# Kernel optimization log

Measured on AMD Instinct MI355X. Metric: run time of the kernel, lower is better.

The kernel has to match this reference:

```python
"""Hybrid bidirectional encoder trunk of DEPTH layers with parallel head groups (Hymba-style).

Each layer: x <- x + W_out( concat[ RMSNorm_A(A(h)) * silu(g_A), RMSNorm_B(B(h)) * silu(g_B) ] ),
with h = RMSNorm(x) and all q/k/v/gate columns from ONE combined input projection of h.
  A: grouped-query attention, per-head RMS-normalised q/k, 2-D axial rotary positions
     (row = t // GRID_W, col = t % GRID_W), dense bidirectional, swept in 128-query blocks.
  B: LongNet-style dilated sliding-window attention, centred (window, dilation) patterns
     (128,1), (512,4), (2048,16), keys gathered by stride, ALiBi distance penalty, the three
     pattern outputs merged per position weighted by their softmax denominators.
Final RMSNorm.
Inputs: x (BATCH, SEQ, D_MODEL) float32 plus stacked per-layer weights.
Output: (BATCH, SEQ, D_MODEL).
"""
import jax, jax.numpy as jnp
from jax import lax
import numpy as np

D_MODEL = 2048
BATCH = 2
SEQ = 8192
DEPTH = 4

HEAD_DIM = 128
A_HEADS = 8
A_KV_HEADS = 2
A_GROUP = A_HEADS // A_KV_HEADS
B_HEADS = 8
D_A = A_HEADS * HEAD_DIM
D_B = B_HEADS * HEAD_DIM
KV_DIM = A_KV_HEADS * HEAD_DIM
D_MIX = D_A + D_B
D_IN = 2 * D_A + 2 * KV_DIM + 4 * D_B
GRID_W = 64
AXIS_DIM = HEAD_DIM // 2
ROPE_THETA = 10000.0
Q_BLOCK = 128
DILATED_PATTERNS = ((128, 1), (512, 4), (2048, 16))
MAX_REACH = 1024
ALIBI_SLOPES = (2.0 ** -np.arange(1, B_HEADS + 1)).astype(np.float32)
SCALE = HEAD_DIM ** -0.5
EPS = 1e-6
NEG_INF = -1e30


def rms_norm(x, w):
    xf = x.astype(jnp.float32)
    y = xf * lax.rsqrt(jnp.mean(xf * xf, axis=-1, keepdims=True) + EPS)
    return (y * w.astype(jnp.float32)).astype(x.dtype)


def axial_rope_tables(T):
    rows = T // GRID_W
    row = jnp.broadcast_to(jnp.arange(rows, dtype=jnp.float32)[:, None], (rows, GRID_W)).reshape(-1)
    col = jnp.broadcast_to(jnp.arange(GRID_W, dtype=jnp.float32)[None, :], (rows, GRID_W)).reshape(-1)
    inv_freq = ROPE_THETA ** (-jnp.arange(0, AXIS_DIM, 2, dtype=jnp.float32) / AXIS_DIM)
    ang_r = row[:, None] * inv_freq[None, :]
    ang_c = col[:, None] * inv_freq[None, :]
    return (jnp.cos(ang_r), jnp.sin(ang_r), jnp.cos(ang_c), jnp.sin(ang_c))


def rotate_axis(x, cos, sin):
    x1, x2 = jnp.split(x, 2, axis=-1)
    return jnp.concatenate([x1 * cos - x2 * sin, x1 * sin + x2 * cos], axis=-1)


def apply_axial_rope(x, tables):
    cr, sr, cc, sc = tables
    xf = x.astype(jnp.float32)
    out = jnp.concatenate([rotate_axis(xf[..., :AXIS_DIM], cr, sr),
                           rotate_axis(xf[..., AXIS_DIM:], cc, sc)], axis=-1)
    return out.astype(x.dtype)


def axial_gqa(q, k, v, q_gain, k_gain, tables):
    B_, T = q.shape[0], q.shape[1]
    nb = T // Q_BLOCK
    q = apply_axial_rope(rms_norm(q, q_gain).transpose(0, 2, 1, 3), tables)
    k = apply_axial_rope(rms_norm(k, k_gain).transpose(0, 2, 1, 3), tables)
    v = v.transpose(0, 2, 1, 3)
    qb = jnp.moveaxis(q.reshape(B_, A_KV_HEADS, A_GROUP, nb, Q_BLOCK, HEAD_DIM), 3, 0)

    def one_block(qblk):
        s = jnp.einsum('bkgqd,bksd->bkgqs', qblk, k, preferred_element_type=jnp.float32) * SCALE
        p = jax.nn.softmax(s, axis=-1).astype(v.dtype)
        return jnp.einsum('bkgqs,bksd->bkgqd', p, v)

    o = lax.map(one_block, qb)
    o = jnp.moveaxis(o, 0, 3).reshape(B_, A_HEADS, T, HEAD_DIM)
    return o.transpose(0, 2, 1, 3).reshape(B_, T, D_A)


def dilated_attention(q, k, v):
    B_, T = q.shape[0], q.shape[1]
    nb = T // Q_BLOCK
    q = q.transpose(0, 2, 1, 3)
    pad = ((0, 0), (0, 0), (MAX_REACH, MAX_REACH), (0, 0))
    kp = jnp.pad(k.transpose(0, 2, 1, 3), pad)
    vp = jnp.pad(v.transpose(0, 2, 1, 3), pad)
    span = Q_BLOCK + 2 * MAX_REACH
    qb = jnp.moveaxis(q.reshape(B_, B_HEADS, nb, Q_BLOCK, HEAD_DIM), 2, 0)

    patterns = []
    for w, d in DILATED_PATTERNS:
        n = w // (2 * d)
        offs = (np.arange(-n, n + 1) * d).astype(np.int32)
        idx = np.arange(Q_BLOCK, dtype=np.int32)[:, None] + MAX_REACH + offs[None, :]
        bias = -ALIBI_SLOPES[:, None, None] * np.abs(offs).astype(np.float32)[None, None, :]
        patterns.append((offs, idx, bias))

    def one_block(args):
        blk, qblk = args
        t0 = blk * Q_BLOCK
        kc = lax.dynamic_slice_in_dim(kp, t0, span, axis=2)
        vc = lax.dynamic_slice_in_dim(vp, t0, span, axis=2)
        outs, lses = [], []
        for offs, idx, bias in patterns:
            kg = kc[:, :, idx, :]
            vg = vc[:, :, idx, :]
            pos = t0 + jnp.arange(Q_BLOCK)[:, None] + offs[None, :]
            valid = (pos >= 0) & (pos < T)
            s = jnp.einsum('bhqd,bhqjd->bhqj', qblk, kg, preferred_element_type=jnp.float32) * SCALE + bias
            s = jnp.where(valid, s, NEG_INF)
            lse = jax.nn.logsumexp(s, axis=-1, keepdims=True)
            p = jnp.exp(s - lse).astype(vg.dtype)
            outs.append(jnp.einsum('bhqj,bhqjd->bhqd', p, vg, preferred_element_type=jnp.float32))
            lses.append(lse)
        wts = jax.nn.softmax(jnp.stack(lses, axis=0), axis=0)
        o = jnp.sum(wts * jnp.stack(outs, axis=0), axis=0)
        return o.astype(qblk.dtype)

    o = lax.map(one_block, (jnp.arange(nb), qb))
    o = jnp.moveaxis(o, 0, 2).reshape(B_, B_HEADS, T, HEAD_DIM)
    return o.transpose(0, 2, 1, 3).reshape(B_, T, D_B)


def setup_inputs(seed: int = 0) -> dict:
    key = jax.random.key(seed)
    ks = jax.random.split(key, 9)
    f32 = jnp.float32
    x = jax.random.normal(ks[0], (BATCH, SEQ, D_MODEL), f32)
    norm_w = 1.0 + 0.02 * jax.random.normal(ks[1], (DEPTH, D_MODEL), f32)
    w_in = jax.random.normal(ks[2], (DEPTH, D_MODEL, D_IN), f32) * D_MODEL ** -0.5
    q_norm_a = 1.0 + 0.02 * jax.random.normal(ks[3], (DEPTH, HEAD_DIM), f32)
    k_norm_a = 1.0 + 0.02 * jax.random.normal(ks[4], (DEPTH, HEAD_DIM), f32)
    out_norm_a = 1.0 + 0.02 * jax.random.normal(ks[5], (DEPTH, D_A), f32)
    out_norm_b = 1.0 + 0.02 * jax.random.normal(ks[6], (DEPTH, D_B), f32)
    w_out = jax.random.normal(ks[7], (DEPTH, D_MIX, D_MODEL), f32) * D_MIX ** -0.5
    final_norm = 1.0 + 0.02 * jax.random.normal(ks[8], (D_MODEL,), f32)
    return {'x': x, 'norm_w': norm_w, 'w_in': w_in, 'q_norm_a': q_norm_a, 'k_norm_a': k_norm_a,
            'out_norm_a': out_norm_a, 'out_norm_b': out_norm_b, 'w_out': w_out, 'final_norm': final_norm}


def reference(x, norm_w, w_in, q_norm_a, k_norm_a, out_norm_a, out_norm_b, w_out, final_norm):
    B_, T, _ = x.shape
    tables = axial_rope_tables(T)
    splits = [int(s) for s in np.cumsum([D_A, KV_DIM, KV_DIM, D_A, D_B, D_B, D_B])]
    for l in range(DEPTH):
        h = rms_norm(x, norm_w[l])
        proj = h @ w_in[l]
        q_a, k_a, v_a, g_a, q_b, k_b, v_b, g_b = jnp.split(proj, splits, axis=-1)
        y_a = axial_gqa(q_a.reshape(B_, T, A_HEADS, HEAD_DIM),
                        k_a.reshape(B_, T, A_KV_HEADS, HEAD_DIM),
                        v_a.reshape(B_, T, A_KV_HEADS, HEAD_DIM),
                        q_norm_a[l], k_norm_a[l], tables)
        y_b = dilated_attention(q_b.reshape(B_, T, B_HEADS, HEAD_DIM),
                                k_b.reshape(B_, T, B_HEADS, HEAD_DIM),
                                v_b.reshape(B_, T, B_HEADS, HEAD_DIM))
        y = jnp.concatenate([rms_norm(y_a, out_norm_a[l]) * jax.nn.silu(g_a),
                             rms_norm(y_b, out_norm_b[l]) * jax.nn.silu(g_b)], axis=-1)
        x = x + y @ w_out[l]
    return rms_norm(x, final_norm)
```

## Files before the change

kernel.hip:

```cpp
#include <hip/hip_runtime.h>
#include <hip/hip_bf16.h>
#include <hip/hip_cooperative_groups.h>
#include <cstdio>
#include <cstdint>
namespace cg = cooperative_groups;

#ifndef MK_DUP
#define MK_DUP 0
#endif
#define DUPREP(k) for (int rep_ = 0; rep_ < 1 + ((MK_DUP >> (k)) & 1); ++rep_)
#ifndef MK_PVPIPE
#define MK_PVPIPE 1
#endif
#ifndef MK_SGB
#define MK_SGB 0
#endif
#ifndef MK_PP
#define MK_PP 1
#endif
#ifndef MK_PROBE_V
#define MK_PROBE_V 0
#endif
#ifndef MK_ONE_LAUNCH
#define MK_ONE_LAUNCH 1
#endif

constexpr int BATCH = 2, T = 8192, DM = 2048, DEPTH = 4, HD = 128, DA = 1024, DB = 1024, DIN = 6656, M = BATCH * T;
constexpr int C_QA = 0, C_KA = 1024, C_VA = 1280, C_GA = 1536, C_QB = 2560, C_KB = 3584, C_VB = 4608, C_GB = 5632;
constexpr int H_QA = 0, H_KA = 8, H_VA = 10, H_GA = 12, H_QB = 20, H_KB = 28, H_VB = 36, H_GB = 44;
constexpr float EPS = 1e-6f;
__device__ __forceinline__ int otid() { int t = threadIdx.x; asm volatile("" : "+v"(t)); return t; }

namespace pg8 {
#define PG8_LAS __attribute__((address_space(3)))
typedef unsigned short bf16_t;
typedef short bf16x8 __attribute__((ext_vector_type(8)));
typedef float f32x4 __attribute__((ext_vector_type(4)));
typedef unsigned u32x4 __attribute__((ext_vector_type(4)));
constexpr int BM = 256, BK = 64, HALF = 128, HTB = HALF * BK * 2  , STAGE_BYTES = 8 * HTB, NXCD = 8, WGM = 8;

__host__ __device__ __forceinline__ int lds_byte(int r, int c) { const int st = (r >> 4) * 2 + (c >> 5), rr = r & 15, cc = c & 31, ob = rr * 64 + cc * 2; return st * 1024 + (ob ^ (((ob >> 9) & 1) << 5)); }
__host__ __device__ __forceinline__ void stage_rc(int b, int& R, int& C) { const int st = b / 1024, sb = b % 1024, swz = sb ^ (((sb >> 9) & 1) << 5); R = (st >> 1) * 16 + swz / 64; C = (st & 1) * 32 + (swz % 64) / 2; }
__host__ __device__ __forceinline__ int perm32(int rho) { const int n = rho >> 4, i = rho & 15; return 8 * (i >> 2) + 4 * n + (i & 3); }

struct Unit { int pm, pn; };
struct Gemm { const bf16_t* A; const bf16_t* Bt; int M, N, K; };

struct StaticOrder {
    int nM, nN, nwg, G, c;
    __host__ __device__ void init(int M, int N, int G_, int c_) { nM = M / BM; nN = N / BM; nwg = nM * nN; G = G_; c = c_; }
    __host__ __device__ bool next(int i, Unit& u) const {
        const long L = (long)i * G + c; if (L >= nwg) return false;
        int wgid = (int)L; { const int q = nwg / NXCD, r = nwg % NXCD, xcd = wgid % NXCD, off = wgid / NXCD; wgid = (xcd < r ? xcd * (q + 1) : r * (q + 1) + (xcd - r) * q) + off; }
        const int nig = WGM * nN, gid = wgid / nig, fm = gid * WGM, gsz = (nM - fm) < WGM ? (nM - fm) : WGM;
        u.pm = fm + ((wgid % nig) % gsz); u.pn = (wgid % nig) / gsz; return true;
    }
    __device__ __forceinline__ void a_ready(const Unit&) const {}
    __device__ __forceinline__ void done(const Unit&) const {}
};

__device__ __forceinline__ unsigned cvt_pk_bf16(float lo, float hi) { unsigned r; asm volatile("v_cvt_pk_bf16_f32 %0, %1, %2" : "=v"(r) : "v"(lo), "v"(hi)); return r; }
typedef float f32x2 __attribute__((ext_vector_type(2)));
__device__ __forceinline__ f32x2 gelu_pk(f32x2 v) {
    const f32x2 av = __builtin_elementwise_abs(v), d = av * 0.2316418882f + 1.0f;
    f32x2 t; t.x = __builtin_amdgcn_rcpf(d.x); t.y = __builtin_amdgcn_rcpf(d.y);
    f32x2 q = t * 0.5307027145f + (-0.7265760135f); q = q * t + 0.7107068705f; q = q * t + (-0.142248368f); q = q * t + 0.127414796f; q = q * t;
    const f32x2 s = (v * v) * (-0.72134752044f);
    f32x2 e; e.x = __builtin_amdgcn_exp2f(s.x); e.y = __builtin_amdgcn_exp2f(s.y);
    const f32x2 m = v * (q * e), r = v - m;
    f32x2 o; o.x = v.x < 0.f ? m.x : r.x; o.y = v.y < 0.f ? m.y : r.y; return o;
}

template <int ACT  > struct EpiBf16 {
    static constexpr bool PERM = true, AFTER_DRAIN = false; static_assert(ACT == 0 || ACT == 1, "EpiBf16: ACT is 0 (none) or 1 (gelu_pk)");
// ... 245 lines not shown
  for (int d0 = 0; d0 < 8; ++d0) { int cb = (d0 * 16 + hi * 8) * 2;
    bf16x8 b0 = *reinterpret_cast<const bf16x8*>((const char*)Ks + KSWZ(r32, cb));
    bf16x8 b1 = *reinterpret_cast<const bf16x8*>((const char*)Ks + KSWZ(32 + r32, cb));
    p0 = __builtin_amdgcn_mfma_f32_32x32x16_bf16(b0, qr[d0], p0, 0, 0, 0);
    p1 = __builtin_amdgcn_mfma_f32_32x32x16_bf16(b1, qr[d0], p1, 0, 0, 0); }
}
__device__ __forceinline__ int v_st(int k, int c) { const int kk = (k & ~0xC) | ((k & 4) << 1) | ((k & 8) >> 1); return ((kk >> 3) * 4 + (c >> 5)) * 512 + ((kk & 7) * 32 + (c & 31)) * 2; }
__device__ __forceinline__ int v_rd_base(int lane) { return ((lane & 3) << 3) | (((lane >> 2) & 3) << 6) | (((lane >> 4) & 1) << 5) | (((lane >> 5) & 1) << 8); }
constexpr int v_rd_off(int d0, int ks, int half) { return d0 * 512 + ks * 4096 + half * 2048; }
template <int OFF> __device__ __forceinline__ s16x4 tr_read(int vb) {
  s16x4 r; asm volatile("ds_read_b64_tr_b16 %0, %1 offset:%2" : "=&v"(r) : "v"(vb), "i"(OFF) : "memory"); return r;
}
template <int D0> __device__ __forceinline__ void pv_one(f32x16& od, int vb, bf16x8 pa0, bf16x8 pa1, bf16x8 pa2, bf16x8 pa3) {
  const s16x4 l0 = tr_read<v_rd_off(D0, 0, 0)>(vb), h0 = tr_read<v_rd_off(D0, 0, 1)>(vb), l1 = tr_read<v_rd_off(D0, 1, 0)>(vb), h1 = tr_read<v_rd_off(D0, 1, 1)>(vb);
  const s16x4 l2 = tr_read<v_rd_off(D0, 2, 0)>(vb), h2 = tr_read<v_rd_off(D0, 2, 1)>(vb), l3 = tr_read<v_rd_off(D0, 3, 0)>(vb), h3 = tr_read<v_rd_off(D0, 3, 1)>(vb);
  asm volatile("s_waitcnt lgkmcnt(0)" ::: "memory"); SBAR();
#define PK(L, H) (bf16x8){L[0], L[1], L[2], L[3], H[0], H[1], H[2], H[3]}
  od = __builtin_amdgcn_mfma_f32_32x32x16_bf16(pa0, PK(l0, h0), od, 0, 0, 0);
  od = __builtin_amdgcn_mfma_f32_32x32x16_bf16(pa1, PK(l1, h1), od, 0, 0, 0);
  od = __builtin_amdgcn_mfma_f32_32x32x16_bf16(pa2, PK(l2, h2), od, 0, 0, 0);
  od = __builtin_amdgcn_mfma_f32_32x32x16_bf16(pa3, PK(l3, h3), od, 0, 0, 0);
#undef PK
}
struct VFrag { s16x4 l0, h0, l1, h1, l2, h2, l3, h3; };
template <int D0> __device__ __forceinline__ void pv_rd(VFrag& f, int vb) {
  f.l0 = tr_read<v_rd_off(D0, 0, 0)>(vb); f.h0 = tr_read<v_rd_off(D0, 0, 1)>(vb); f.l1 = tr_read<v_rd_off(D0, 1, 0)>(vb); f.h1 = tr_read<v_rd_off(D0, 1, 1)>(vb);
  f.l2 = tr_read<v_rd_off(D0, 2, 0)>(vb); f.h2 = tr_read<v_rd_off(D0, 2, 1)>(vb); f.l3 = tr_read<v_rd_off(D0, 3, 0)>(vb); f.h3 = tr_read<v_rd_off(D0, 3, 1)>(vb);
}
__device__ __forceinline__ void pv_mm(f32x16& od, const VFrag& f, bf16x8 pa0, bf16x8 pa1, bf16x8 pa2, bf16x8 pa3) {
#define PK(L, H) (bf16x8){L[0], L[1], L[2], L[3], H[0], H[1], H[2], H[3]}
  od = __builtin_amdgcn_mfma_f32_32x32x16_bf16(pa0, PK(f.l0, f.h0), od, 0, 0, 0);
  od = __builtin_amdgcn_mfma_f32_32x32x16_bf16(pa1, PK(f.l1, f.h1), od, 0, 0, 0);
  od = __builtin_amdgcn_mfma_f32_32x32x16_bf16(pa2, PK(f.l2, f.h2), od, 0, 0, 0);
  od = __builtin_amdgcn_mfma_f32_32x32x16_bf16(pa3, PK(f.l3, f.h3), od, 0, 0, 0);
#undef PK
}
#define PV_WAIT(n) do { asm volatile("s_waitcnt lgkmcnt(" #n ")" ::: "memory"); SBAR(); } while (0)
__device__ __forceinline__ void pv_d0(f32x16* o, int vb, bf16x8 pa0, bf16x8 pa1, bf16x8 pa2, bf16x8 pa3) {
#if MK_PVPIPE
  VFrag fa, fb;
  pv_rd<0>(fa, vb); pv_rd<1>(fb, vb);
  PV_WAIT(8); pv_mm(o[0], fa, pa0, pa1, pa2, pa3); SBAR();
  pv_rd<2>(fa, vb);
  PV_WAIT(8); pv_mm(o[1], fb, pa0, pa1, pa2, pa3); SBAR();
  pv_rd<3>(fb, vb);
  PV_WAIT(8); pv_mm(o[2], fa, pa0, pa1, pa2, pa3); SBAR();
  PV_WAIT(0); pv_mm(o[3], fb, pa0, pa1, pa2, pa3);
#else
  pv_one<0>(o[0], vb, pa0, pa1, pa2, pa3); pv_one<1>(o[1], vb, pa0, pa1, pa2, pa3); pv_one<2>(o[2], vb, pa0, pa1, pa2, pa3); pv_one<3>(o[3], vb, pa0, pa1, pa2, pa3);
#endif
}
constexpr int crow0(int r) { return (r & 3) + 8 * (r >> 2); }
constexpr float LOG2E = 1.4426950408889634f;
__device__ __forceinline__ void partialSM_dil(f32x16& p0, f32x16& p1, float& m_reg, float& mn, float& alpha, float dq, float dlo, float dhi, float nslopeC) {
  constexpr float C = SCALE * LOG2E;
#pragma unroll
  for (int r = 0; r < 16; ++r) {
    const float d0 = dq + (float)crow0(r), d1 = d0 + 32.f;
    const float t0 = fmaf(p0[r], C, nslopeC * fabsf(d0)), t1 = fmaf(p1[r], C, nslopeC * fabsf(d1));
    p0[r] = (d0 >= dlo && d0 <= dhi) ? t0 : -1e30f;
    p1[r] = (d1 >= dlo && d1 <= dhi) ? t1 : -1e30f;
  }
  float pmax = p0[0];
#pragma unroll
  for (int r = 1; r < 16; ++r) pmax = fmaxf(pmax, p0[r]);
#pragma unroll
  for (int r = 0; r < 16; ++r) pmax = fmaxf(pmax, p1[r]);
  { auto rr = __builtin_amdgcn_permlane32_swap(__float_as_uint(pmax), __float_as_uint(pmax), false, false);
    pmax = fmaxf(__uint_as_float(rr[0]), __uint_as_float(rr[1])); }
  if (__builtin_expect(__all(pmax - m_reg <= THR * LOG2E), 1)) { mn = m_reg; alpha = 1.f; }
  else { mn = fmaxf(m_reg, pmax); alpha = __builtin_amdgcn_exp2f(m_reg - mn); m_reg = mn; }
#pragma unroll
  for (int r = 0; r < 16; ++r) { p0[r] = p0[r] - mn; p1[r] = p1[r] - mn; }
#pragma unroll
  for (int r = 0; r < 16; ++r) p0[r] = __builtin_amdgcn_exp2f(p0[r]);
}

template <bool DIL>
__device__ __forceinline__ void attn_body(const bf16* __restrict__ Qb, const bf16* __restrict__ Kh, const bf16* __restrict__ Vh, long qs, long ks,
                                          bf16* __restrict__ Ob, long os, float* __restrict__ lse_o, int lse_s, int i0, int nsub, float nslopeC, int seq, char* lds) {
  typedef __attribute__((address_space(3))) unsigned lds_u32;
  using St = Stage<bf16>;
  const int tid = otid(), wid = __builtin_amdgcn_readfirstlane(tid >> 6), lane = tid & 63, r32 = lane & 31, hi = lane >> 5;
  char* V_lds = lds + 4 * SHM_K; char* K_lds = lds;
  float* ws = (float*)(lds + 4 * SHM_K + 4 * SHM_V) + wid * 64; float* li_l = ws; float* al_l = ws + 32;
  float m_reg = -1e30f, l_reg = 0; f32x16 o[4] = {}; bf16x8 qr[8];
  const bf16* Qw = Qb + (long)(wid * QBLK + r32) * qs + hi * 8;
#pragma unroll
  for (int d0 = 0; d0 < 8; ++d0) qr[d0] = St::ld8(Qw + d0 * 16);
  const int vb0 = (int)(uintptr_t)V_lds + v_rd_base(lane);
  const int kb = DIL ? i0 - 64 : 0;
#define KROW(k) (DIL ? (long)min(max(kb + (k), 0), nsub - 1) : (long)(k))
  int krow[2], kcol[2], vrow[2], vcol[2];
#pragma unroll
  for (int i = 0; i < 2; ++i) { const int pc = 2 * wid + i;
    krow[i] = pc * 4 + (lane >> 4); kcol[i] = (((lane & 15) ^ (krow[i] & 7)) << 3);
    const int sub = pc * 2 + (lane >> 5), kk = ((sub >> 2) << 3) + ((lane & 31) >> 2);
    vrow[i] = (kk & ~0xC) | ((kk & 4) << 1) | ((kk & 8) >> 1); vcol[i] = ((sub & 3) << 5) + ((lane & 3) << 3); }
  unsigned kdo[2], vdo[2];
#pragma unroll
  for (int i = 0; i < 2; ++i) { kdo[i] = (unsigned)(krow[i] * (int)ks + kcol[i]); vdo[i] = (unsigned)(vrow[i] * (int)ks + vcol[i]); }
#define DMA(t, buf) do { if constexpr (DIL) { _Pragma("unroll") for (int i_ = 0; i_ < 2; ++i_) { \
      __builtin_amdgcn_global_load_lds((const unsigned*)(Kh + KROW((t) * KVBLK + krow[i_]) * ks + kcol[i_]), (lds_u32*)(K_lds + (buf) * SHM_K + (2 * wid + i_) * 1024), 16, 0, 0); \
      __builtin_amdgcn_global_load_lds((const unsigned*)(Vh + KROW((t) * KVBLK + vrow[i_]) * ks + vcol[i_]), (lds_u32*)(V_lds + (buf) * SHM_V + (2 * wid + i_) * 1024), 16, 0, 0); } } \
    else { const bf16* Kt_ = Kh + (long)(t) * (KVBLK * ks); const bf16* Vt_ = Vh + (long)(t) * (KVBLK * ks); _Pragma("unroll") for (int i_ = 0; i_ < 2; ++i_) { \
      __builtin_amdgcn_global_load_lds((const unsigned*)(Kt_ + kdo[i_]), (lds_u32*)(K_lds + (buf) * SHM_K + (2 * wid + i_) * 1024), 16, 0, 0); \
      __builtin_amdgcn_global_load_lds((const unsigned*)(Vt_ + vdo[i_]), (lds_u32*)(V_lds + (buf) * SHM_V + (2 * wid + i_) * 1024), 16, 0, 0); } } } while (0)
#define ENDSTEP(j) do { if ((j) + 2 < NT) asm volatile("s_waitcnt vmcnt(4) lgkmcnt(0)\n\ts_barrier" ::: "memory"); else asm volatile("s_waitcnt vmcnt(0) lgkmcnt(0)\n\ts_barrier" ::: "memory"); } while (0)
#define RESC(a) do { if (__any((a) < 1.f)) { if (hi == 0) al_l[r32] = (a); asm volatile("s_waitcnt lgkmcnt(0)" ::: "memory"); \
    for (int d = 0; d < 4; ++d) for (int r = 0; r < 16; ++r) o[d][r] *= al_l[crow(r, hi)]; } } while (0)
#define PSM(P0, P1, MN, AL, jt) do { if constexpr (DIL) { const int t_ = otid(), iq_ = (t_ >> 6) * QBLK + (t_ & 31), hi_ = (t_ >> 5) & 1; \
      partialSM_dil(P0, P1, m_reg, MN, AL, (float)(-64 - iq_ + 4 * hi_ + 64 * (jt)), fmaxf(-64.f, (float)(-(i0 + iq_))), fminf(64.f, (float)(nsub - 1 - (i0 + iq_))), nslopeC); } \
    else partialSM(P0, P1, m_reg, MN, AL); } while (0)
#if MK_SGB
#define SGB_A() do { __builtin_amdgcn_sched_group_barrier(0x100, 4, 0); \
    _Pragma("unroll") for (int g_ = 0; g_ < 12; ++g_) { __builtin_amdgcn_sched_group_barrier(0x008, 1, 0); __builtin_amdgcn_sched_group_barrier(0x100, 1, 0); __builtin_amdgcn_sched_group_barrier(0x002, 6, 0); } \
    _Pragma("unroll") for (int g_ = 0; g_ < 4; ++g_) { __builtin_amdgcn_sched_group_barrier(0x008, 1, 0); __builtin_amdgcn_sched_group_barrier(0x002, 6, 0); } } while (0)
#else
#define SGB_A() do {} while (0)
#endif
#define KBUF(j) ((const bf16*)(K_lds + ((j) & 3) * SHM_K))
#define VBUF(j) (vb0 + ((j) & 3) * (int)SHM_V)
  f32x16 pA0, pA1, pB0, pB1; float mnA, mnB, alA, alB; bf16x8 pa0, pa1, pa2, pa3; const int NT = DIL ? 6 : seq / KVBLK;
  DMA(0, 0); DMA(1, 1);
  if constexpr (!DIL && MK_PP) { DMA(2, 2); asm volatile("s_waitcnt vmcnt(8)\n\ts_barrier" ::: "memory"); }
  else asm volatile("s_waitcnt vmcnt(4)\n\ts_barrier" ::: "memory");
  struct KFrag { bf16x8 a, b; };
  int koff[8];
#pragma unroll
  for (int d0 = 0; d0 < 8; ++d0) koff[d0] = KSWZ(r32, (d0 * 16 + hi * 8) * 2);
  const int kbase0 = (int)(uintptr_t)K_lds;
#define KRD(f, d0, kb) asm volatile("ds_read_b128 %0, %2\n\tds_read_b128 %1, %2 offset:8192" : "=&v"(f.a), "=&v"(f.b) : "v"((kb) + koff[d0]) : "memory")
#define QMM(f, d0) do { pA0 = __builtin_amdgcn_mfma_f32_32x32x16_bf16(f.a, qr[d0], pA0, 0, 0, 0); pA1 = __builtin_amdgcn_mfma_f32_32x32x16_bf16(f.b, qr[d0], pA1, 0, 0, 0); } while (0)
#define LW(n) do { asm volatile("s_waitcnt lgkmcnt(" #n ")" ::: "memory"); SBAR(); } while (0)
  if constexpr (DIL) {
    const int rlo = wid >> 1;
    for (int j = 0; j < NT; ++j) {
      if (j + 2 < NT) DMA(j + 2, (j + 2) & 3);
      if (j >= rlo && j <= rlo + 2) {
        SBAR();
        { const int kb_ = kbase0 + (j & 3) * (int)SHM_K; KFrag k0_, k1_, k2_;
          KRD(k0_, 0, kb_); KRD(k1_, 1, kb_); KRD(k2_, 2, kb_); pA0 = f32x16{}; pA1 = f32x16{};
          LW(4); QMM(k0_, 0); SBAR(); KRD(k0_, 3, kb_);
          LW(4); QMM(k1_, 1); SBAR(); KRD(k1_, 4, kb_);
          LW(4); QMM(k2_, 2); SBAR(); KRD(k2_, 5, kb_);
          LW(4); QMM(k0_, 3); SBAR(); KRD(k0_, 6, kb_);
          LW(4); QMM(k1_, 4); SBAR(); KRD(k1_, 7, kb_);
          LW(4); QMM(k2_, 5); SBAR();
          LW(2); QMM(k0_, 6); SBAR();
          LW(0); QMM(k1_, 7); SBAR(); }
        PSM(pA0, pA1, mnA, alA, j); RESC(alA);
        finishSM(pA0, pA1, alA, l_reg, pa0, pa1, pa2, pa3); SBAR();
        pv_d0(o, VBUF(j), pa0, pa1, pa2, pa3);
      }
      if (j + 1 < NT) ENDSTEP(j);
    }
  } else if constexpr (MK_PP) {
    const bool grpB = wid >= 4;
#define PP_BAR(VM) do { if (VM) { asm volatile("s_waitcnt vmcnt(4) lgkmcnt(0)\n\ts_barrier" ::: "memory"); } else { asm volatile("s_waitcnt vmcnt(0) lgkmcnt(0)\n\ts_barrier" ::: "memory"); } } while (0)
#define PP_BAR_PLAIN() asm volatile("s_waitcnt lgkmcnt(0)\n\ts_barrier" ::: "memory")
    if (grpB) PP_BAR_PLAIN();
    qkt(pA0, pA1, KBUF(0), qr, r32, hi);
    if (grpB) PP_BAR(2 < NT); else PP_BAR_PLAIN();
    for (int t = 0; t < NT; ++t) {
      if (grpB && t + 3 < NT) DMA(t + 3, (t + 3) & 3);
      PSM(pA0, pA1, mnA, alA, t); RESC(alA);
      finishSM(pA0, pA1, alA, l_reg, pa0, pa1, pa2, pa3);
#if MK_PROBE_V
      { float dm_ = alA;
#pragma unroll
        for (int q_ = 0; q_ < 32; ++q_) asm volatile("v_add_f32 %0, %0, %0" : "+v"(dm_));
        if (dm_ == 123.456f) l_reg += 1.f; }
#endif
      if (!grpB) PP_BAR(t + 2 < NT); else PP_BAR_PLAIN();
      if (!grpB && t + 3 < NT) DMA(t + 3, (t + 3) & 3);
      SBAR();
      if (t + 1 < NT) {
        const int kb_ = kbase0 + ((t + 1) & 3) * (int)SHM_K, vb_ = VBUF(t);
        KFrag k0_, k1_, k2_; VFrag fa_, fb_;
        KRD(k0_, 0, kb_); KRD(k1_, 1, kb_); KRD(k2_, 2, kb_); pv_rd<0>(fa_, vb_);
        pA0 = f32x16{}; pA1 = f32x16{};
        LW(12); QMM(k0_, 0); SBAR(); KRD(k0_, 3, kb_);
        LW(12); QMM(k1_, 1); SBAR(); KRD(k1_, 4, kb_);
        LW(4);  pv_mm(o[0], fa_, pa0, pa1, pa2, pa3); SBAR(); pv_rd<1>(fb_, vb_);
        QMM(k2_, 2); SBAR(); KRD(k2_, 5, kb_);
        LW(12); QMM(k0_, 3); SBAR(); KRD(k0_, 6, kb_);
        LW(4);  pv_mm(o[1], fb_, pa0, pa1, pa2, pa3); SBAR(); pv_rd<2>(fa_, vb_);
        QMM(k1_, 4); SBAR(); KRD(k1_, 7, kb_);
        LW(12); QMM(k2_, 5); SBAR();
        LW(2);  pv_mm(o[2], fa_, pa0, pa1, pa2, pa3); SBAR(); pv_rd<3>(fb_, vb_);
        QMM(k0_, 6); SBAR();
        LW(8);  QMM(k1_, 7); SBAR();
        LW(0);  pv_mm(o[3], fb_, pa0, pa1, pa2, pa3);
      } else pv_d0(o, VBUF(t), pa0, pa1, pa2, pa3);
      if (t + 1 < NT) { if (grpB) PP_BAR(t + 3 < NT); else PP_BAR_PLAIN(); }
    }
    if (!grpB) PP_BAR_PLAIN();
#undef PP_BAR
#undef PP_BAR_PLAIN
#undef KRD
#undef QMM
#undef LW
  } else {
  if (2 < NT) DMA(2, 2);
  qkt(pA0, pA1, KBUF(0), qr, r32, hi); PSM(pA0, pA1, mnA, alA, 0);
  ENDSTEP(0);
  for (int j = 1; j + 1 < NT; j += 2) {
    if (j + 2 < NT) DMA(j + 2, (j + 2) & 3);
    SBAR(); qkt(pB0, pB1, KBUF(j), qr, r32, hi);
    finishSM(pA0, pA1, alA, l_reg, pa0, pa1, pa2, pa3); SGB_A(); SBAR();
    pv_d0(o, VBUF(j - 1), pa0, pa1, pa2, pa3); PSM(pB0, pB1, mnB, alB, j);
    RESC(alB); ENDSTEP(j);
    if (j + 3 < NT) DMA(j + 3, (j + 3) & 3);
    SBAR(); qkt(pA0, pA1, KBUF(j + 1), qr, r32, hi);
    finishSM(pB0, pB1, alB, l_reg, pa0, pa1, pa2, pa3); SGB_A(); SBAR();
    pv_d0(o, VBUF(j), pa0, pa1, pa2, pa3); PSM(pA0, pA1, mnA, alA, j + 1);
    RESC(alA); ENDSTEP(j + 1);
  }
  SBAR(); qkt(pB0, pB1, KBUF(NT - 1), qr, r32, hi);
  finishSM(pA0, pA1, alA, l_reg, pa0, pa1, pa2, pa3); SBAR();
  pv_d0(o, VBUF(NT - 2), pa0, pa1, pa2, pa3); PSM(pB0, pB1, mnB, alB, NT - 1);
  RESC(alB);
  finishSM(pB0, pB1, alB, l_reg, pa0, pa1, pa2, pa3); SBAR();
  pv_d0(o, VBUF(NT - 1), pa0, pa1, pa2, pa3);
  }
  if (hi == 0) li_l[r32] = l_reg; asm volatile("s_waitcnt lgkmcnt(0)" ::: "memory");
  if constexpr (DIL) { if (hi == 0) lse_o[(long)(wid * QBLK + r32) * lse_s] = m_reg + __log2f(l_reg); }
  float rli[16];
#pragma unroll
  for (int r = 0; r < 16; ++r) rli[r] = __builtin_amdgcn_rcpf(li_l[crow(r, hi)]);
  bf16* Ow = Ob + (long)(wid * QBLK) * os;
#pragma unroll
  for (int r = 0; r < 16; ++r) { const int orow = crow(r, hi);
#pragma unroll
    for (int d0 = 0; d0 < 4; ++d0) Ow[(long)orow * os + d0 * 32 + r32] = __float2bfloat16(o[d0][r] * rli[r]); }
  asm volatile("s_waitcnt lgkmcnt(0)\n\ts_barrier" ::: "memory");
#undef KROW
#undef DMA
#undef ENDSTEP
#undef RESC
#undef PSM
#undef KBUF
#undef SGB_A
#undef VBUF
// ... 124 lines not shown
        } else {
            XB_SPIN(xb_ld(&bar[XB_XGEN(b.x)]) == gen, bar);
            __builtin_amdgcn_fence(__ATOMIC_ACQUIRE, "agent");
            asm volatile("s_waitcnt vmcnt(0)" ::: "memory");
        }
    }
    __syncthreads();
}

constexpr size_t WS_CTL = 539 * MiB, CTL_BYTES = 16384;
constexpr int MISC_OFF = 147456 - 128;
__device__ __forceinline__ void gate_row(int m, int lane, const bf16_t* __restrict__ YA, const bf16_t* __restrict__ YB, const float* __restrict__ LSE, const bf16_t* __restrict__ PROJ,
                                         const float* __restrict__ wa, const float* __restrict__ wb, bf16_t* __restrict__ H) {
                    float ya[2][8], yb[2][8]; float ssa = 0.f, ssb = 0.f;
#pragma unroll
                    for (int j = 0; j < 2; ++j) { const int c = lane + 64 * j, hh = c >> 4;
                        const v4u a = *(const v4u*)(YA + (size_t)m * DA + 8 * c);
                        ya[j][0] = bflo(a.x); ya[j][1] = bfhi(a.x); ya[j][2] = bflo(a.y); ya[j][3] = bfhi(a.y); ya[j][4] = bflo(a.z); ya[j][5] = bfhi(a.z); ya[j][6] = bflo(a.w); ya[j][7] = bfhi(a.w);
                        const float l0 = LSE[((size_t)0 * M + m) * 8 + hh], l1 = LSE[((size_t)1 * M + m) * 8 + hh], l2 = LSE[((size_t)2 * M + m) * 8 + hh];
                        const float mx = fmaxf(l0, fmaxf(l1, l2)); const float e0 = __builtin_amdgcn_exp2f(l0 - mx), e1 = __builtin_amdgcn_exp2f(l1 - mx), e2 = __builtin_amdgcn_exp2f(l2 - mx);
                        const float inv = 1.0f / (e0 + e1 + e2); const float w0 = e0 * inv, w1 = e1 * inv, w2 = e2 * inv;
                        const v4u b0 = *(const v4u*)(YB + ((size_t)0 * M + m) * DB + 8 * c), b1 = *(const v4u*)(YB + ((size_t)1 * M + m) * DB + 8 * c), b2 = *(const v4u*)(YB + ((size_t)2 * M + m) * DB + 8 * c);
                        yb[j][0] = w0 * bflo(b0.x) + w1 * bflo(b1.x) + w2 * bflo(b2.x); yb[j][1] = w0 * bfhi(b0.x) + w1 * bfhi(b1.x) + w2 * bfhi(b2.x);
                        yb[j][2] = w0 * bflo(b0.y) + w1 * bflo(b1.y) + w2 * bflo(b2.y); yb[j][3] = w0 * bfhi(b0.y) + w1 * bfhi(b1.y) + w2 * bfhi(b2.y);
                        yb[j][4] = w0 * bflo(b0.z) + w1 * bflo(b1.z) + w2 * bflo(b2.z); yb[j][5] = w0 * bfhi(b0.z) + w1 * bfhi(b1.z) + w2 * bfhi(b2.z);
                        yb[j][6] = w0 * bflo(b0.w) + w1 * bflo(b1.w) + w2 * bflo(b2.w); yb[j][7] = w0 * bfhi(b0.w) + w1 * bfhi(b1.w) + w2 * bfhi(b2.w);
#pragma unroll
                        for (int i = 0; i < 8; ++i) { ssa += ya[j][i] * ya[j][i]; ssb += yb[j][i] * yb[j][i]; } }
                    const float ra = 1.0f / sqrtf(wave_sum(ssa) * (1.0f / DA) + EPS), rb = 1.0f / sqrtf(wave_sum(ssb) * (1.0f / DB) + EPS);
#pragma unroll
                    for (int j = 0; j < 2; ++j) { const int c = lane + 64 * j;
                        const v4u ga = *(const v4u*)(PROJ + ((size_t)(H_GA + (c >> 4)) * M + m) * HD + 8 * (c & 15)), gb = *(const v4u*)(PROJ + ((size_t)(H_GB + (c >> 4)) * M + m) * HD + 8 * (c & 15));
                        const float gaf[8] = {bflo(ga.x), bfhi(ga.x), bflo(ga.y), bfhi(ga.y), bflo(ga.z), bfhi(ga.z), bflo(ga.w), bfhi(ga.w)};
                        const float gbf[8] = {bflo(gb.x), bfhi(gb.x), bflo(gb.y), bfhi(gb.y), bflo(gb.z), bfhi(gb.z), bflo(gb.w), bfhi(gb.w)};
                        const f32x4 wa0 = *(const f32x4*)(wa + 8 * c), wa1 = *(const f32x4*)(wa + 8 * c + 4), wb0 = *(const f32x4*)(wb + 8 * c), wb1 = *(const f32x4*)(wb + 8 * c + 4);
                        float za[8], zb[8];
#pragma unroll
                        for (int i = 0; i < 8; ++i) { const float wai = i < 4 ? wa0[i & 3] : wa1[i & 3], wbi = i < 4 ? wb0[i & 3] : wb1[i & 3];
                            const float sa = gaf[i] / (1.0f + __expf(-gaf[i])), sb = gbf[i] / (1.0f + __expf(-gbf[i]));
                            za[i] = ya[j][i] * ra * wai * sa; zb[i] = yb[j][i] * rb * wbi * sb; }
                        v4u oa, ob; oa.x = pk2(za[0], za[1]); oa.y = pk2(za[2], za[3]); oa.z = pk2(za[4], za[5]); oa.w = pk2(za[6], za[7]);
                        ob.x = pk2(zb[0], zb[1]); ob.y = pk2(zb[2], zb[3]); ob.z = pk2(zb[4], zb[5]); ob.w = pk2(zb[6], zb[7]);
                        *(v4u*)(H + (size_t)m * DM + 8 * c) = oa; *(v4u*)(H + (size_t)m * DM + DA + 8 * c) = ob; }
}

struct Params { const float *x, *norm_w, *w_in, *qn, *kn, *ona, *onb, *w_out, *fnorm; float* out; unsigned char* ws; int ph_lo, ph_hi; };

__global__ void __launch_bounds__(512, 2) mk_fwd(Params p) {
    extern __shared__ __attribute__((aligned(16))) unsigned char lds[];
    volatile LAS unsigned* MISC = (volatile LAS unsigned*)((LAS unsigned char*)lds + MISC_OFF);
    if (threadIdx.x < 32) MISC[threadIdx.x] = 0u;
    __syncthreads();
    XcdBarrier bar = xcd_barrier_post((unsigned*)(p.ws + WS_CTL), MISC + 8);
    for (int ph = p.ph_lo; ph < p.ph_hi; ++ph) {
        const int tid = otid(), lane = tid & 63, wave = __builtin_amdgcn_readfirstlane(tid >> 6);
        int G = gridDim.x, bx = blockIdx.x; asm volatile("" : "+s"(G), "+s"(bx));
        const int vcu = (G % 8 == 0) ? (bx % 8) * (G / 8) + bx / 8 : bx;
        const int gw = vcu * 8 + wave, NGW = G * 8;
        size_t zoff = 0; asm volatile("" : "+s"(zoff));
        unsigned char* ws = p.ws + zoff;
        bf16_t* W1T = (bf16_t*)(ws + WS_W1T); bf16_t* W2T = (bf16_t*)(ws + WS_W2T); bf16_t* H = (bf16_t*)(ws + WS_H); bf16_t* PROJ = (bf16_t*)(ws + WS_PROJ);
        bf16_t* YA = (bf16_t*)(ws + WS_YA); bf16_t* YB = (bf16_t*)(ws + WS_YB); float* LSE = (float*)(ws + WS_LSE);
        float* RCOS = (float*)(ws + WS_ROPE); float* RSIN = RCOS + 192 * 32;
        bf16_t* XB = (bf16_t*)(ws + WS_XB); float* ROWSQ = (float*)(ws + WS_ROWSQ);
        if (ph == 0) {
            LAS float* scr = (LAS float*)((LAS unsigned char*)lds + wave * 16384);
            constexpr int I1 = (DM / 64) * (DIN / 32), I2 = (DM / 64) * (DM / 32), IL = I1 + I2;
            DUPREP(0) for (int it = gw; it < DEPTH * IL; it += NGW) {
                const int l = it / IL, r = it % IL;
                if (r < I1) p0_transpose_item(p.w_in + (size_t)l * DM * DIN, DM, DIN, W1T + (size_t)l * DIN * DM, scr, r, lane, p.norm_w + (size_t)l * DM);
                else p0_transpose_item(p.w_out + (size_t)l * DM * DM, DM, DM, W2T + (size_t)l * DM * DM, scr, r - I1, lane, nullptr);
            }
            for (int m = gw; m < M; m += NGW) {
                const f32x4* xr = (const f32x4*)(p.x + (size_t)m * DM) + lane; v2u* o8 = (v2u*)(XB + (size_t)m * DM) + lane; float sq = 0.f;
#pragma unroll
                for (int j = 0; j < 8; ++j) { const f32x4 v = xr[64 * j]; v2u w; w.x = pk2(v.x, v.y); w.y = pk2(v.z, v.w); o8[64 * j] = w;
                    const float r0 = bflo(w.x), r1 = bfhi(w.x), r2 = bflo(w.y), r3 = bfhi(w.y); sq += (r0 * r0 + r1 * r1) + (r2 * r2 + r3 * r3); }
                sq = wave_sum(sq); if (lane < 32) ROWSQ[(size_t)m * 32 + lane] = (lane == 0) ? sq : 0.f;
            }
            for (int i = gw * 64 + lane; i < 192 * 32; i += NGW * 64) {
                const int pos = i >> 5, f = i & 31; const float pv = (float)(pos < 128 ? pos : pos - 128);
                float s, c; sincos_acc(pv * INV_FREQ[f], s, c); RCOS[i] = c; RSIN[i] = s;
            }
        } else if (ph == N_PHASES - 1) {
            for (int m = gw; m < M; m += NGW) {
                f32x4* xr = (f32x4*)(p.out + (size_t)m * DM) + lane; const f32x4* wr_ = (const f32x4*)p.fnorm + lane; const v2u* xb8 = (const v2u*)(XB + (size_t)m * DM) + lane;
                const float rstd = 1.0f / sqrtf(wave_sum(lane < 32 ? ROWSQ[((size_t)DEPTH * M + m) * 32 + lane] : 0.f) * (1.0f / DM) + EPS);
#pragma unroll
                for (int j = 0; j < 8; ++j) { const v2u w = xb8[64 * j]; const f32x4 v = {bflo(w.x), bfhi(w.x), bflo(w.y), bfhi(w.y)}; xr[64 * j] = v * rstd * wr_[64 * j]; }
            }
        } else {
            const int l = (ph - 1) / 5, st = (ph - 1) % 5 + 1;
            if (st == 1) {
                pg8::Gemm g{XB, W1T + (size_t)l * DIN * DM, M, DIN, DM}; pg8::StaticOrder S; S.init(M, DIN, G, bx);
                pg8::EpiHeadMajor E{PROJ, M, ROWSQ + (size_t)l * M * 32, 1.0f / DM, EPS};
#ifndef MK_NO_G1
                DUPREP(2) pg8::gemm_phase<pg8::EpiHeadMajor, pg8::StaticOrder, PG8_ALIGN, PG8_SP2>((PG8_LAS unsigned char*)lds, g, S, E);
#endif
            } else if (st == 2) {
                const float* qg = p.qn + l * HD; const float* kg = p.kn + l * HD;
                constexpr int QKU = 4;
                for (int it0 = gw; it0 < M * 10 / 4; it0 += QKU * NGW) {
                    const int j = lane & 15, half = j >> 3, jj = j & 7, e = half * 64 + 4 * jj;
                    v2u a[QKU], b[QKU]; f32x4 cs[QKU], sn[QKU]; bf16_t* pp[QKU]; bool isq[QKU];
#pragma unroll
                    for (int u = 0; u < QKU; ++u) { const int it = min(it0 + u * NGW, M * 10 / 4 - 1);
                        const int g = it * 4 + (lane >> 4), row = g / 10, hs = g - row * 10; isq[u] = hs < 8;
                        pp[u] = PROJ + ((size_t)hs * M + row) * HD + e; a[u] = *(const v2u*)pp[u]; b[u] = *(const v2u*)(pp[u] + 32);
                        const int t = row & (T - 1), pos = half ? 128 + (t & 63) : (t >> 6);
                        cs[u] = *(const f32x4*)(RCOS + pos * 32 + 4 * jj); sn[u] = *(const f32x4*)(RSIN + pos * 32 + 4 * jj); }
                    asm volatile("" ::: "memory");
#pragma unroll
                    for (int u = 0; u < QKU; ++u) {
                        float x1[4] = {bflo(a[u].x), bfhi(a[u].x), bflo(a[u].y), bfhi(a[u].y)}, x2[4] = {bflo(b[u].x), bfhi(b[u].x), bflo(b[u].y), bfhi(b[u].y)};
                        float ss = 0.f;
#pragma unroll
                        for (int i = 0; i < 4; ++i) ss += x1[i] * x1[i] + x2[i] * x2[i];
                        ss += __shfl_xor(ss, 1); ss += __shfl_xor(ss, 2); ss += __shfl_xor(ss, 4); ss += __shfl_xor(ss, 8);
                        const float rstd = 1.0f / sqrtf(ss * (1.0f / HD) + EPS);
                        const float* gn = isq[u] ? qg : kg;
                        const f32x4 g1 = *(const f32x4*)(gn + e), g2 = *(const f32x4*)(gn + e + 32);
                        float o1[4], o2[4];
#pragma unroll
                        for (int i = 0; i < 4; ++i) { const float y1 = x1[i] * rstd * g1[i], y2 = x2[i] * rstd * g2[i]; o1[i] = y1 * cs[u][i] - y2 * sn[u][i]; o2[i] = y1 * sn[u][i] + y2 * cs[u][i]; }
                        v2u w1, w2; w1.x = pk2(o1[0], o1[1]); w1.y = pk2(o1[2], o1[3]); w2.x = pk2(o2[0], o2[1]); w2.y = pk2(o2[2], o2[3]);
                        if (it0 + u * NGW < M * 10 / 4) { *(v2u*)pp[u] = w1; *(v2u*)(pp[u] + 32) = w2; }
                    }
                }
#ifndef MK_NO_DIL
                DUPREP(3) for (int u = vcu; u < 1536; u += G) {
                    const int pt = u >> 9, rem = u & 511, b = rem >> 8, h = (rem >> 5) & 7, w = rem & 31;
                    const int d = (pt == 0) ? 1 : (pt == 1) ? 4 : 16, res = w & (d - 1), blk = w / d, i0 = blk * 256, nsub = T / d;
                    const float slope = __builtin_amdgcn_exp2f(-(float)(h + 1));
                    const float nslopeC = -slope * (float)d * att::LOG2E;
                    const size_t tok0 = (size_t)b * T + res;
                    const att::bf16* Pb = (const att::bf16*)PROJ + ((size_t)h * M + tok0) * HD;
                    const long rs = (long)d * HD;
                    att::attn_body<true>(Pb + (size_t)H_QB * M * HD + (long)i0 * rs, Pb + (size_t)H_KB * M * HD, Pb + (size_t)H_VB * M * HD, rs, rs,
                                         (att::bf16*)YB + ((size_t)pt * M + tok0 + (size_t)i0 * d) * DB + h * HD, (long)d * DB,
                                         LSE + ((size_t)pt * M + tok0 + (size_t)i0 * d) * 8 + h, d * 8, i0, nsub, nslopeC, 0, (char*)lds);
                }
#endif
            } else if (st == 3) {
#ifndef MK_NO_DENSE
                DUPREP(4) for (int u = vcu; u < 512; u += G) {
                    const int combo = u >> 7, b = combo >> 1, kvh = combo & 1, h = kvh * 4 + ((u >> 5) & 3), qb = u & 31;
                    const att::bf16* Pb = (const att::bf16*)PROJ + (size_t)b * T * HD;
                    att::attn_body<false>(Pb + ((size_t)(H_QA + h) * M + qb * 256) * HD, Pb + (size_t)(H_KA + kvh) * M * HD, Pb + (size_t)(H_VA + kvh) * M * HD, HD, HD,
                                          (att::bf16*)YA + ((size_t)b * T + qb * 256) * DA + h * HD, DA, nullptr, 0, 0, 0, 0.f, T, (char*)lds);
                }
#endif
            } else if (st == 4) {
                const float* wa = p.ona + (size_t)l * DA; const float* wb = p.onb + (size_t)l * DB;
                DUPREP(5) for (int m = gw; m < M; m += 2 * NGW) {
                    gate_row(m, lane, YA, YB, LSE, PROJ, wa, wb, H);
                    if (m + NGW < M) gate_row(m + NGW, lane, YA, YB, LSE, PROJ, wa, wb, H);
                }
            } else {
                pg8::Gemm g{H, W2T + (size_t)l * DM * DM, M, DM, DM}; pg8::StaticOrder S; S.init(M, DM, G, bx);
                pg8::EpiResF32 E{XB, ROWSQ + (size_t)(l + 1) * M * 32, DM};
#ifndef MK_NO_G2
                pg8::gemm_phase<pg8::EpiResF32, pg8::StaticOrder, PG8_ALIGN, PG8_SP2>((PG8_LAS unsigned char*)lds, g, S, E);
#endif
            }
        }
        if (ph + 1 < p.ph_hi) { if (ph == 0) cg::this_grid().sync(); else xcd_barrier(bar); if (MK_DUP & 64) xcd_barrier(bar); }
    }
}

extern "C" void kernel_launch(void* const* d_in, const int* in_sizes, int n_in, void* d_out, int out_size, void* d_ws, size_t ws_size, hipStream_t stream) {
    static int grid = 0;
    if (grid == 0) {
        if (n_in != 9 || in_sizes[0] != M * DM || out_size != M * DM || ws_size < WS_END) { fprintf(stderr, "kernel_launch: unexpected shapes (n_in %d, ws %zu)\n", n_in, ws_size); grid = -1; return; }
        int dev = 0, cus = 0, per_cu = 0;
        hipGetDevice(&dev); hipDeviceGetAttribute(&cus, hipDeviceAttributeMultiprocessorCount, dev);
        if (hipFuncSetAttribute((const void*)mk_fwd, hipFuncAttributeMaxDynamicSharedMemorySize, LDS_BYTES) != hipSuccess) { fprintf(stderr, "kernel_launch: hipFuncSetAttribute failed\n"); grid = -1; return; }
        if (hipOccupancyMaxActiveBlocksPerMultiprocessor(&per_cu, (const void*)mk_fwd, 512, LDS_BYTES) != hipSuccess || per_cu < 1) per_cu = 1;
// ... 19 lines not shown
```

Before: 5.694 ms.

## Fold softmax max-subtraction into QK MFMA accumulator init and prescale Q

Result: no change. 5.615 ms (-1.4%).

```diff
diff --git a/kernel.hip b/kernel.hip
--- a/kernel.hip
+++ b/kernel.hip
@@ -20,6 +20,9 @@
 #endif
 #ifndef MK_PROBE_V
 #define MK_PROBE_V 0
+#endif
+#ifndef MK_NEGM
+#define MK_NEGM 1
 #endif
 #ifndef MK_ONE_LAUNCH
 #define MK_ONE_LAUNCH 1
@@ -371,6 +374,21 @@
 }
 constexpr int crow0(int r) { return (r & 3) + 8 * (r >> 2); }
 constexpr float LOG2E = 1.4426950408889634f;
+__device__ __forceinline__ void partialSM_neg(f32x16& p0, f32x16& p1, float& m_reg, f32x16& negm, float& alpha) {
+  float pmax = p0[0];
+#pragma unroll
+  for (int r = 1; r < 16; ++r) pmax = fmaxf(pmax, p0[r]);
+#pragma unroll
+  for (int r = 0; r < 16; ++r) pmax = fmaxf(pmax, p1[r]);
+  { auto rr = __builtin_amdgcn_permlane32_swap(__float_as_uint(pmax), __float_as_uint(pmax), false, false);
+    pmax = fmaxf(__uint_as_float(rr[0]), __uint_as_float(rr[1])); }
+  if (__builtin_expect(__all(pmax <= THR), 1)) { alpha = 1.f; }
+  else { const float dl = fmaxf(pmax, 0.f); m_reg += dl; alpha = __builtin_amdgcn_exp2f(-dl);
+#pragma unroll
+    for (int r = 0; r < 16; ++r) { p0[r] -= dl; p1[r] -= dl; negm[r] = -m_reg; } }
+#pragma unroll
+  for (int r = 0; r < 16; ++r) p0[r] = __builtin_amdgcn_exp2f(p0[r]);
+}
 __device__ __forceinline__ void partialSM_dil(f32x16& p0, f32x16& p1, float& m_reg, float& mn, float& alpha, float dq, float dlo, float dhi, float nslopeC) {
   constexpr float C = SCALE * LOG2E;
 #pragma unroll
@@ -445,11 +463,11 @@
   if constexpr (!DIL && MK_PP) { DMA(2, 2); asm volatile("s_waitcnt vmcnt(8)\n\ts_barrier" ::: "memory"); }
   else asm volatile("s_waitcnt vmcnt(4)\n\ts_barrier" ::: "memory");
   struct KFrag { bf16x8 a, b; };
-  int koff[8];
-#pragma unroll
-  for (int d0 = 0; d0 < 8; ++d0) koff[d0] = KSWZ(r32, (d0 * 16 + hi * 8) * 2);
+  int koff[4];
+#pragma unroll
+  for (int d0 = 0; d0 < 4; ++d0) koff[d0] = KSWZ(r32, (d0 * 16 + hi * 8) * 2);
   const int kbase0 = (int)(uintptr_t)K_lds;
-#define KRD(f, d0, kb) asm volatile("ds_read_b128 %0, %2\n\tds_read_b128 %1, %2 offset:8192" : "=&v"(f.a), "=&v"(f.b) : "v"((kb) + koff[d0]) : "memory")
+#define KRD(f, d0, kb) asm volatile("ds_read_b128 %0, %2 offset:%3\n\tds_read_b128 %1, %2 offset:%4" : "=&v"(f.a), "=&v"(f.b) : "v"((kb) + koff[(d0) & 3]), "i"(((d0) >> 2) * 128), "i"(((d0) >> 2) * 128 + 8192) : "memory")
 #define QMM(f, d0) do { pA0 = __builtin_amdgcn_mfma_f32_32x32x16_bf16(f.a, qr[d0], pA0, 0, 0, 0); pA1 = __builtin_amdgcn_mfma_f32_32x32x16_bf16(f.b, qr[d0], pA1, 0, 0, 0); } while (0)
 #define LW(n) do { asm volatile("s_waitcnt lgkmcnt(" #n ")" ::: "memory"); SBAR(); } while (0)
   if constexpr (DIL) {
@@ -476,6 +494,9 @@
     }
   } else if constexpr (MK_PP) {
     const bool grpB = wid >= 4;
+#if MK_NEGM
+    m_reg = 0.f; f32x16 negm = f32x16{};
+#endif
 #define PP_BAR(VM) do { if (VM) { asm volatile("s_waitcnt vmcnt(4) lgkmcnt(0)\n\ts_barrier" ::: "memory"); } else { asm volatile("s_waitcnt vmcnt(0) lgkmcnt(0)\n\ts_barrier" ::: "memory"); } } while (0)
 #define PP_BAR_PLAIN() asm volatile("s_waitcnt lgkmcnt(0)\n\ts_barrier" ::: "memory")
     if (grpB) PP_BAR_PLAIN();
@@ -483,7 +504,11 @@
     if (grpB) PP_BAR(2 < NT); else PP_BAR_PLAIN();
     for (int t = 0; t < NT; ++t) {
       if (grpB && t + 3 < NT) DMA(t + 3, (t + 3) & 3);
+#if MK_NEGM
+      partialSM_neg(pA0, pA1, m_reg, negm, alA); RESC(alA);
+#else
       PSM(pA0, pA1, mnA, alA, t); RESC(alA);
+#endif
       finishSM(pA0, pA1, alA, l_reg, pa0, pa1, pa2, pa3);
 #if MK_PROBE_V
       { float dm_ = alA;
@@ -496,19 +521,23 @@
       SBAR();
       if (t + 1 < NT) {
         const int kb_ = kbase0 + ((t + 1) & 3) * (int)SHM_K, vb_ = VBUF(t);
-        KFrag k0_, k1_, k2_; VFrag fa_, fb_;
-        KRD(k0_, 0, kb_); KRD(k1_, 1, kb_); KRD(k2_, 2, kb_); pv_rd<0>(fa_, vb_);
+        KFrag k0_, k1_; VFrag fa_, fb_;
+        KRD(k0_, 0, kb_); KRD(k1_, 1, kb_); pv_rd<0>(fa_, vb_);
+#if MK_NEGM
+        LW(10); pA0 = __builtin_amdgcn_mfma_f32_32x32x16_bf16(k0_.a, qr[0], negm, 0, 0, 0); pA1 = __builtin_amdgcn_mfma_f32_32x32x16_bf16(k0_.b, qr[0], negm, 0, 0, 0); SBAR(); KRD(k0_, 2, kb_);
+#else
         pA0 = f32x16{}; pA1 = f32x16{};
-        LW(12); QMM(k0_, 0); SBAR(); KRD(k0_, 3, kb_);
-        LW(12); QMM(k1_, 1); SBAR(); KRD(k1_, 4, kb_);
+        LW(10); QMM(k0_, 0); SBAR(); KRD(k0_, 2, kb_);
+#endif
+        LW(10); QMM(k1_, 1); SBAR(); KRD(k1_, 3, kb_);
         LW(4);  pv_mm(o[0], fa_, pa0, pa1, pa2, pa3); SBAR(); pv_rd<1>(fb_, vb_);
-        QMM(k2_, 2); SBAR(); KRD(k2_, 5, kb_);
-        LW(12); QMM(k0_, 3); SBAR(); KRD(k0_, 6, kb_);
+        LW(10); QMM(k0_, 2); SBAR(); KRD(k0_, 4, kb_);
+        LW(10); QMM(k1_, 3); SBAR(); KRD(k1_, 5, kb_);
         LW(4);  pv_mm(o[1], fb_, pa0, pa1, pa2, pa3); SBAR(); pv_rd<2>(fa_, vb_);
-        QMM(k1_, 4); SBAR(); KRD(k1_, 7, kb_);
-        LW(12); QMM(k2_, 5); SBAR();
-        LW(2);  pv_mm(o[2], fa_, pa0, pa1, pa2, pa3); SBAR(); pv_rd<3>(fb_, vb_);
-        QMM(k0_, 6); SBAR();
+        LW(10); QMM(k0_, 4); SBAR(); KRD(k0_, 6, kb_);
+        LW(10); QMM(k1_, 5); SBAR(); KRD(k1_, 7, kb_);
+        LW(4);  pv_mm(o[2], fa_, pa0, pa1, pa2, pa3); SBAR(); pv_rd<3>(fb_, vb_);
+        LW(10); QMM(k0_, 6); SBAR();
         LW(8);  QMM(k1_, 7); SBAR();
         LW(0);  pv_mm(o[3], fb_, pa0, pa1, pa2, pa3);
       } else pv_d0(o, VBUF(t), pa0, pa1, pa2, pa3);
@@ -739,6 +768,13 @@
     if (threadIdx.x < 32) MISC[threadIdx.x] = 0u;
     __syncthreads();
     XcdBarrier bar = xcd_barrier_post((unsigned*)(p.ws + WS_CTL), MISC + 8);
+    if (p.ph_lo == 0) {
+        float* RCOS0 = (float*)(p.ws + WS_ROPE); float* RSIN0 = RCOS0 + 192 * 32;
+        for (int i = blockIdx.x * 512 + threadIdx.x; i < 192 * 32; i += gridDim.x * 512) {
+            const int pos = i >> 5, f = i & 31; const float pv = (float)(pos < 128 ? pos : pos - 128);
+            float sn_, cs_; sincos_acc(pv * INV_FREQ[f], sn_, cs_); RCOS0[i] = cs_; RSIN0[i] = sn_;
+        }
+    }
     for (int ph = p.ph_lo; ph < p.ph_hi; ++ph) {
         const int tid = otid(), lane = tid & 63, wave = __builtin_amdgcn_readfirstlane(tid >> 6);
         int G = gridDim.x, bx = blockIdx.x; asm volatile("" : "+s"(G), "+s"(bx));
@@ -765,10 +801,6 @@
                     const float r0 = bflo(w.x), r1 = bfhi(w.x), r2 = bflo(w.y), r3 = bfhi(w.y); sq += (r0 * r0 + r1 * r1) + (r2 * r2 + r3 * r3); }
                 sq = wave_sum(sq); if (lane < 32) ROWSQ[(size_t)m * 32 + lane] = (lane == 0) ? sq : 0.f;
             }
-            for (int i = gw * 64 + lane; i < 192 * 32; i += NGW * 64) {
-                const int pos = i >> 5, f = i & 31; const float pv = (float)(pos < 128 ? pos : pos - 128);
-                float s, c; sincos_acc(pv * INV_FREQ[f], s, c); RCOS[i] = c; RSIN[i] = s;
-            }
         } else if (ph == N_PHASES - 1) {
             for (int m = gw; m < M; m += NGW) {
                 f32x4* xr = (f32x4*)(p.out + (size_t)m * DM) + lane; const f32x4* wr_ = (const f32x4*)p.fnorm + lane; const v2u* xb8 = (const v2u*)(XB + (size_t)m * DM) + lane;
@@ -806,10 +838,11 @@
                         ss += __shfl_xor(ss, 1); ss += __shfl_xor(ss, 2); ss += __shfl_xor(ss, 4); ss += __shfl_xor(ss, 8);
                         const float rstd = 1.0f / sqrtf(ss * (1.0f / HD) + EPS);
                         const float* gn = isq[u] ? qg : kg;
+                        const float qsc = (MK_NEGM && isq[u]) ? att::SCALE * att::LOG2E : 1.0f;
                         const f32x4 g1 = *(const f32x4*)(gn + e), g2 = *(const f32x4*)(gn + e + 32);
                         float o1[4], o2[4];
 #pragma unroll
-                        for (int i = 0; i < 4; ++i) { const float y1 = x1[i] * rstd * g1[i], y2 = x2[i] * rstd * g2[i]; o1[i] = y1 * cs[u][i] - y2 * sn[u][i]; o2[i] = y1 * sn[u][i] + y2 * cs[u][i]; }
+                        for (int i = 0; i < 4; ++i) { const float y1 = x1[i] * rstd * g1[i], y2 = x2[i] * rstd * g2[i]; o1[i] = (y1 * cs[u][i] - y2 * sn[u][i]) * qsc; o2[i] = (y1 * sn[u][i] + y2 * cs[u][i]) * qsc; }
                         v2u w1, w2; w1.x = pk2(o1[0], o1[1]); w1.y = pk2(o1[2], o1[3]); w2.x = pk2(o2[0], o2[1]); w2.y = pk2(o2[2], o2[3]);
                         if (it0 + u * NGW < M * 10 / 4) { *(v2u*)pp[u] = w1; *(v2u*)(pp[u] + 32) = w2; }
                     }
```
